# Kernel tuning notes

Measured on AMD Instinct MI355X. Metric: run time of the kernel, lower is better.

The kernel has to match this reference:

```python
import jax
import jax.numpy as jnp
from jax import lax

D_MODEL = 4096
BATCH = 2
SEQ = 4096
DEPTH = 2
DEC_BATCH = 8
DEC_SEQ = 16
PAST_LEN = 1024

CHUNK = 64
N_AB = (DEPTH + 1) // 2
N_C = DEPTH // 2
D_A = D_MODEL // 2
A_GROUPS = 8
A_GROUP_DIM = D_A // A_GROUPS
GMLP_CHUNK = 128
D_B = D_MODEL // 2
H_B = 16
DH_B = D_B // H_B
Q_BLOCK = 128
AB_IN = 2 * D_A + 3 * D_B + H_B
H_C = 8
DK_C = D_MODEL // (2 * H_C)
DV_C = D_MODEL // H_C
C_IN = 2 * H_C * DK_C + 2 * H_C * DV_C + 2 * H_C
D_FF = -(-8 * D_MODEL // (3 * 256)) * 256
EPS = 1e-6
FOX_FORGET_BIAS = 3.0
MLSTM_FORGET_BIAS = 3.0


def rmsnorm(x, g):
    x32 = x.astype(jnp.float32)
    y = x32 * lax.rsqrt(jnp.mean(x32 * x32, axis=-1, keepdims=True) + EPS)
    return (y * g.astype(jnp.float32)).astype(x.dtype)


def swiglu(h, w_gate, w_up, w_down):
    return (jax.nn.silu(h @ w_gate) * (h @ w_up)) @ w_down


def gmlp_spatial_gate(u, v, w_s, b):
    B, T, _ = u.shape
    L = min(T, GMLP_CHUNK)
    nc = T // L
    w = jnp.tril(w_s[:, :L, :L])
    vc = v.reshape(B, nc, L, A_GROUPS, A_GROUP_DIM)
    gate = jnp.einsum('grs,bcsgd->bcrgd', w, vc) + b[:, :L].T[None, None, :, :, None]
    return (u.reshape(B, nc, L, A_GROUPS, A_GROUP_DIM) * gate).reshape(B, T, D_A)


def fox_block(qb, cq, k, v, ck, qpos):
    s = jnp.einsum('bqhd,bkhd->bhqk', qb, k, preferred_element_type=jnp.float32) * (DH_B ** -0.5)
    s = s + cq[..., :, None] - ck[..., None, :]
    kpos = jnp.arange(k.shape[1])
    s = jnp.where(kpos[None, :] <= qpos[:, None], s, -jnp.inf)
    p = jax.nn.softmax(s, axis=-1)
    return jnp.einsum('bhqk,bkhd->bqhd', p.astype(v.dtype), v)


def ab_project(h, w_in, b_f):
    B, T, _ = h.shape
    cuts = [D_A, 2 * D_A, 2 * D_A + D_B, 2 * D_A + 2 * D_B, 2 * D_A + 3 * D_B]
    u, va, q, k, vb, f_pre = jnp.split(h @ w_in, cuts, axis=-1)
    logf = jax.nn.log_sigmoid(f_pre.astype(jnp.float32) + b_f.astype(jnp.float32))
    q = q.reshape(B, T, H_B, DH_B)
    k = k.reshape(B, T, H_B, DH_B)
    vb = vb.reshape(B, T, H_B, DH_B)
    return u, va, q, k, vb, logf


def ab_merge(a, o, w_out):
    B, T, _ = a.shape
    return jnp.concatenate([a.astype(o.dtype), o.reshape(B, T, D_B)], axis=-1) @ w_out


def ab_prompt(h, w_in, w_s, b_gm, b_f, w_out):
    B, T, _ = h.shape
    u, va, q, k, v, logf = ab_project(h, w_in, b_f)
    a = gmlp_spatial_gate(u, va, w_s, b_gm)
    ck = jnp.cumsum(logf, axis=1).transpose(0, 2, 1)

    def query_block(i):
        start = i * Q_BLOCK
        qb = lax.dynamic_slice_in_dim(q, start, Q_BLOCK, axis=1)
        cq = lax.dynamic_slice_in_dim(ck, start, Q_BLOCK, axis=2)
        return fox_block(qb, cq, k, v, ck, start + jnp.arange(Q_BLOCK))

    o = lax.map(query_block, jnp.arange(T // Q_BLOCK))
    o = jnp.moveaxis(o, 0, 1).reshape(B, T, H_B, DH_B)
    y = ab_merge(a, o, w_out).astype(h.dtype)
    return y, k, v, logf


def ab_sample(h, cache_k, cache_v, cache_logf, w_in, w_s, b_gm, b_f, w_out):
    B, S, _ = h.shape
    P = cache_k.shape[1]
    u, va, q, k, v, logf = ab_project(h, w_in, b_f)
    a = gmlp_spatial_gate(u, va, w_s, b_gm)
    k_all = jnp.concatenate([cache_k.astype(k.dtype), k], axis=1)
    v_all = jnp.concatenate([cache_v.astype(v.dtype), v], axis=1)
    lf_all = jnp.concatenate([cache_logf.astype(jnp.float32), logf], axis=1)
    ck = jnp.cumsum(lf_all, axis=1).transpose(0, 2, 1)
    o = fox_block(q, ck[:, :, P:], k_all, v_all, ck, P + jnp.arange(S))
    y = ab_merge(a, o, w_out).astype(h.dtype)
    return y, k, v, logf, va


def mlstm_chunk(carry, inp):
    c, n, m = carry
    q, k, v, ig, lf = inp
    L = q.shape[2]
    causal = jnp.tril(jnp.ones((L, L), dtype=bool))
    b = jnp.cumsum(lf, axis=-1)
    dlog = jnp.where(causal, b[..., :, None] - b[..., None, :] + ig[..., None, :], -jnp.inf)
    g = b + m[..., None]
    m_t = jnp.maximum(g, jnp.max(dlog, axis=-1))
    w_intra = jnp.exp(dlog - m_t[..., None])
    w_inter = jnp.exp(g - m_t)
    s = jnp.einsum('bhtd,bhsd->bhts', q, k) * w_intra
    num = jnp.einsum('bhts,bhsv->bhtv', s, v) + w_inter[..., None] * jnp.einsum('bhtd,bhdv->bhtv', q, c)
    den = jnp.sum(s, axis=-1) + w_inter * jnp.einsum('bhtd,bhd->bht', q, n)
    h = num / jnp.maximum(jnp.abs(den), jnp.exp(-m_t))[..., None]
    b_end = b[..., -1]
    to_end = b_end[..., None] - b + ig
    m_new = jnp.maximum(b_end + m, jnp.max(to_end, axis=-1))
    w_s = jnp.exp(to_end - m_new[..., None])
    w_c = jnp.exp(b_end + m - m_new)
    c_new = w_c[..., None, None] * c + jnp.einsum('bhsd,bhsv->bhdv', k * w_s[..., None], v)
    n_new = w_c[..., None] * n + jnp.einsum('bhs,bhsd->bhd', w_s, k)
    return (c_new, n_new, m_new), h


def mlstm_mixer(h, c0, n0, m0, w_in, b_i, b_f, g_norm, w_out):
    B, T, _ = h.shape
    cuts = [H_C * DK_C, 2 * H_C * DK_C, 2 * H_C * DK_C + H_C * DV_C,
            2 * H_C * DK_C + 2 * H_C * DV_C, 2 * H_C * DK_C + 2 * H_C * DV_C + H_C]
    q, k, v, o_pre, i_pre, f_pre = jnp.split(h @ w_in, cuts, axis=-1)
    q = q.reshape(B, T, H_C, DK_C).transpose(0, 2, 1, 3).astype(jnp.float32)
    k = k.reshape(B, T, H_C, DK_C).transpose(0, 2, 1, 3).astype(jnp.float32) * (DK_C ** -0.5)
    v = v.reshape(B, T, H_C, DV_C).transpose(0, 2, 1, 3).astype(jnp.float32)
    ig = (i_pre.astype(jnp.float32) + b_i.astype(jnp.float32)).transpose(0, 2, 1)
    lf = jax.nn.log_sigmoid(f_pre.astype(jnp.float32) + b_f.astype(jnp.float32)).transpose(0, 2, 1)
    L = min(T, CHUNK)
    nc = T // L

    def blocks(t):
        return jnp.moveaxis(t.reshape((B, H_C, nc, L) + t.shape[3:]), 2, 0)

    init = (c0.astype(jnp.float32), n0.astype(jnp.float32), m0.astype(jnp.float32))
    (c, n, m), hs = lax.scan(mlstm_chunk, init, (blocks(q), blocks(k), blocks(v), blocks(ig), blocks(lf)))
    hs = jnp.moveaxis(hs, 0, 2).reshape(B, H_C, T, DV_C).transpose(0, 2, 1, 3)
    hn = hs * lax.rsqrt(jnp.mean(hs * hs, axis=-1, keepdims=True) + EPS) * g_norm.astype(jnp.float32).reshape(H_C, DV_C)
    out = jax.nn.sigmoid(o_pre.astype(jnp.float32)) * hn.reshape(B, T, H_C * DV_C)
    y = out.astype(h.dtype) @ w_out
    return y, c, n, m


def setup_inputs(seed: int = 0) -> dict:
    key = jax.random.key(seed)
    ks = jax.random.split(key, 24)

    def nrm(k, shape, scale):
        return jax.random.normal(k, shape, jnp.float32) * scale

    return {
        'x_prompt': nrm(ks[0], (BATCH, SEQ, D_MODEL), 1.0),
        'x_sample': nrm(ks[1], (DEC_BATCH, DEC_SEQ, D_MODEL), 1.0),
        'cache_fox_k': nrm(ks[2], (N_AB, DEC_BATCH, PAST_LEN, H_B, DH_B), 1.0),
        'cache_fox_v': nrm(ks[3], (N_AB, DEC_BATCH, PAST_LEN, H_B, DH_B), 1.0),
        'cache_fox_logf': jax.nn.log_sigmoid(FOX_FORGET_BIAS + nrm(ks[4], (N_AB, DEC_BATCH, PAST_LEN, H_B), 1.0)),
        'state_mlstm_c': nrm(ks[5], (N_C, DEC_BATCH, H_C, DK_C, DV_C), 0.1),
        'state_mlstm_n': nrm(ks[6], (N_C, DEC_BATCH, H_C, DK_C), 0.1),
        'state_mlstm_m': nrm(ks[7], (N_C, DEC_BATCH, H_C), 1.0),
        'norm_mix': 1.0 + nrm(ks[8], (DEPTH, D_MODEL), 0.02),
        'norm_ffn': 1.0 + nrm(ks[9], (DEPTH, D_MODEL), 0.02),
        'norm_final': 1.0 + nrm(ks[10], (D_MODEL,), 0.02),
        'ab_w_in': nrm(ks[11], (N_AB, D_MODEL, AB_IN), D_MODEL ** -0.5),
        'ab_w_out': nrm(ks[12], (N_AB, D_A + D_B, D_MODEL), (D_A + D_B) ** -0.5),
        'gmlp_w_s': nrm(ks[13], (N_AB, A_GROUPS, GMLP_CHUNK, GMLP_CHUNK), GMLP_CHUNK ** -0.5),
        'gmlp_b': 1.0 + nrm(ks[14], (N_AB, A_GROUPS, GMLP_CHUNK), 0.02),
        'fox_b_f': FOX_FORGET_BIAS + nrm(ks[15], (N_AB, H_B), 0.1),
        'c_w_in': nrm(ks[16], (N_C, D_MODEL, C_IN), D_MODEL ** -0.5),
        'c_b_i': nrm(ks[17], (N_C, H_C), 0.1),
        'c_b_f': MLSTM_FORGET_BIAS + nrm(ks[18], (N_C, H_C), 0.1),
        'c_head_norm': 1.0 + nrm(ks[19], (N_C, H_C * DV_C), 0.02),
        'c_w_out': nrm(ks[20], (N_C, H_C * DV_C, D_MODEL), (H_C * DV_C) ** -0.5),
        'ffn_w_gate': nrm(ks[21], (DEPTH, D_MODEL, D_FF), D_MODEL ** -0.5),
        'ffn_w_up': nrm(ks[22], (DEPTH, D_MODEL, D_FF), D_MODEL ** -0.5),
        'ffn_w_down': nrm(ks[23], (DEPTH, D_FF, D_MODEL), D_FF ** -0.5),
    }


def reference(x_prompt, x_sample, cache_fox_k, cache_fox_v, cache_fox_logf, state_mlstm_c, state_mlstm_n,
              state_mlstm_m, norm_mix, norm_ffn, norm_final, ab_w_in, ab_w_out, gmlp_w_s, gmlp_b, fox_b_f,
              c_w_in, c_b_i, c_b_f, c_head_norm, c_w_out, ffn_w_gate, ffn_w_up, ffn_w_down):
    yp, ys = x_prompt, x_sample
    pk, pv, plf, pc, pn, pm = [], [], [], [], [], []
    sk, sv, slf, sgv, sc, sn, sm = [], [], [], [], [], [], []
    for layer in range(DEPTH):
        j = layer // 2
        hp = rmsnorm(yp, norm_mix[layer])
        hs = rmsnorm(ys, norm_mix[layer])
        if layer % 2 == 0:
            mp, k_p, v_p, lf_p = ab_prompt(hp, ab_w_in[j], gmlp_w_s[j], gmlp_b[j], fox_b_f[j], ab_w_out[j])
            ms, k_s, v_s, lf_s, gv_s = ab_sample(hs, cache_fox_k[j], cache_fox_v[j], cache_fox_logf[j],
                                                 ab_w_in[j], gmlp_w_s[j], gmlp_b[j], fox_b_f[j], ab_w_out[j])
            pk.append(k_p); pv.append(v_p); plf.append(lf_p)
            sk.append(k_s); sv.append(v_s); slf.append(lf_s); sgv.append(gv_s)
        else:
            bp = yp.shape[0]
            c0 = jnp.zeros((bp, H_C, DK_C, DV_C), jnp.float32)
            n0 = jnp.zeros((bp, H_C, DK_C), jnp.float32)
            m0 = jnp.zeros((bp, H_C), jnp.float32)
            mp, c_p, n_p, m_p = mlstm_mixer(hp, c0, n0, m0, c_w_in[j], c_b_i[j], c_b_f[j], c_head_norm[j], c_w_out[j])
            ms, c_s, n_s, m_s = mlstm_mixer(hs, state_mlstm_c[j], state_mlstm_n[j], state_mlstm_m[j],
                                            c_w_in[j], c_b_i[j], c_b_f[j], c_head_norm[j], c_w_out[j])
            pc.append(c_p); pn.append(n_p); pm.append(m_p)
            sc.append(c_s); sn.append(n_s); sm.append(m_s)
        yp = yp + mp
        ys = ys + ms
        yp = yp + swiglu(rmsnorm(yp, norm_ffn[layer]), ffn_w_gate[layer], ffn_w_up[layer], ffn_w_down[layer])
        ys = ys + swiglu(rmsnorm(ys, norm_ffn[layer]), ffn_w_gate[layer], ffn_w_up[layer], ffn_w_down[layer])
    yp = rmsnorm(yp, norm_final)
    ys = rmsnorm(ys, norm_final)
    return (yp, ys, jnp.stack(pk), jnp.stack(pv), jnp.stack(plf), jnp.stack(pc), jnp.stack(pn), jnp.stack(pm),
            jnp.stack(sk), jnp.stack(sv), jnp.stack(slf), jnp.stack(sgv), jnp.stack(sc), jnp.stack(sn), jnp.stack(sm))
```

## Files before the change

kernel.hip:

```cpp
#include <hip/hip_runtime.h>
#include <cstdio>
#include <cstdint>
namespace pg8 {
#define PG8_LAS __attribute__((address_space(3)))
typedef unsigned short bf16_t;
typedef short bf16x8 __attribute__((ext_vector_type(8)));
typedef float f32x4 __attribute__((ext_vector_type(4)));
typedef unsigned u32x4 __attribute__((ext_vector_type(4)));
constexpr int BM = 256, BK = 64, HALF = 128, HTB = HALF * BK * 2  , STAGE_BYTES = 8 * HTB, NXCD = 8, WGM = 8;

__host__ __device__ __forceinline__ int lds_byte(int r, int c) { const int st = (r >> 4) * 2 + (c >> 5), rr = r & 15, cc = c & 31, ob = rr * 64 + cc * 2; return st * 1024 + (ob ^ (((ob >> 9) & 1) << 5)); }
__host__ __device__ __forceinline__ void stage_rc(int b, int& R, int& C) { const int st = b / 1024, sb = b % 1024, swz = sb ^ (((sb >> 9) & 1) << 5); R = (st >> 1) * 16 + swz / 64; C = (st & 1) * 32 + (swz % 64) / 2; }
__host__ __device__ __forceinline__ int perm32(int rho) { const int n = rho >> 4, i = rho & 15; return 8 * (i >> 2) + 4 * n + (i & 3); }

struct Unit { int pm, pn, kt0, nkt, slab; };
struct Gemm { const bf16_t* A; const bf16_t* Bt; int M, N, K; };

struct StaticOrder {
    int nM, nN, nwg, G, c, ktiles;
    __host__ __device__ void init(int M, int N, int K, int G_, int c_) { nM = M / BM; nN = N / BM; nwg = nM * nN; G = G_; c = c_; ktiles = K / BK; }
    __host__ __device__ bool next(int i, Unit& u) const {
        const long L = (long)i * G + c; if (L >= nwg) return false;
        int wgid = (int)L; { const int q = nwg / NXCD, r = nwg % NXCD, xcd = wgid % NXCD, off = wgid / NXCD; wgid = (xcd < r ? xcd * (q + 1) : r * (q + 1) + (xcd - r) * q) + off; }
        const int nig = WGM * nN, gid = wgid / nig, fm = gid * WGM, gsz = (nM - fm) < WGM ? (nM - fm) : WGM;
// ... 247 lines not shown
constexpr size_t O_SGV = O_SLF + (size_t)NS * HB;
constexpr size_t O_SC = O_SGV + (size_t)NS * DA;
constexpr size_t O_SN = O_SC + (size_t)DEC_B * HC * DKC * DVC;
constexpr size_t O_SM = O_SN + (size_t)DEC_B * HC * DKC;
constexpr size_t O_END = O_SM + (size_t)DEC_B * HC;
enum { I_XP = 0, I_XS, I_CK, I_CV, I_CLF, I_SC, I_SN, I_SM, I_NMIX, I_NFFN, I_NFIN, I_ABWIN, I_ABWOUT, I_GWS, I_GB, I_FBF, I_CWIN, I_CBI, I_CBF, I_CHN, I_CWOUT, I_FG, I_FU, I_FD, N_IN };
constexpr size_t MiB = 1u << 20;
constexpr size_t WS_CTL = 0, CTL_ZERO_BYTES = 1 * MiB;
constexpr size_t WS_WABIN = 1 * MiB;
constexpr size_t WS_WABF = 81 * MiB;
constexpr size_t WS_WABOUT = 82 * MiB;
constexpr size_t WS_WCIN = 114 * MiB;
constexpr size_t WS_WCIF = 210 * MiB;
constexpr size_t WS_WCOUT = 211 * MiB;
constexpr size_t WS_WGU0 = 243 * MiB;
constexpr size_t WS_WGU1 = 415 * MiB;
constexpr size_t WS_WDN0 = 587 * MiB;
constexpr size_t WS_WDN1 = 673 * MiB;
constexpr size_t WS_H = 759 * MiB;
constexpr size_t WS_Y = 825 * MiB;
constexpr size_t WS_PROJ = 957 * MiB;
constexpr size_t WS_MIX = 1155 * MiB;
constexpr size_t WS_G = 1221 * MiB;
constexpr size_t WS_GATES = 1400 * MiB;
constexpr size_t WS_SLAB = 1401 * MiB;
constexpr size_t WS_GS = 1435 * MiB;
constexpr size_t WS_PB = 1436 * MiB;
constexpr size_t WS_END = 1444 * MiB;
static_assert(WS_WABIN + (size_t)AB_N * D * 2 <= WS_WABF && WS_WCIN + (size_t)C_N * D * 2 <= WS_WCIF && WS_WGU0 + (size_t)2 * DFF * D * 2 <= WS_WGU1 && WS_WGU1 + (size_t)2 * DFF * D * 2 <= WS_WDN0, "ws map 1");
static_assert(WS_WDN0 + (size_t)DFF * D * 2 <= WS_WDN1 && WS_WDN1 + (size_t)DFF * D * 2 <= WS_H && WS_H + (size_t)MP * D * 2 <= WS_Y && WS_Y + (size_t)MP * D * 4 <= WS_PROJ, "ws map 2");
static_assert(WS_PROJ + (size_t)MP * C_N * 2 <= WS_MIX && WS_MIX + (size_t)MP * D * 2 <= WS_G && WS_G + (size_t)MP * DFF * 2 <= WS_END, "ws map 3");
constexpr int CW_BAR = 4096;
constexpr size_t CTL_SSQ = 524288;
constexpr int RING_BYTES = 131072, MISC_OFF = RING_BYTES, LDS_BYTES = 147456;
}

typedef unsigned short bf16_t;
typedef float f32x4 __attribute__((ext_vector_type(4)));
typedef short bf16x8 __attribute__((ext_vector_type(8)));
typedef unsigned u32x4 __attribute__((ext_vector_type(4)));
typedef unsigned u32x2 __attribute__((ext_vector_type(2)));
#define LDS_WAIT() asm volatile("s_waitcnt lgkmcnt(0)" ::: "memory")
#define VM_WAIT() asm volatile("s_waitcnt vmcnt(0)" ::: "memory")
using pg8::cvt_pk_bf16;

__device__ __forceinline__ float wave_sum(float v) {
#pragma unroll
    for (int o = 1; o < 64; o <<= 1) v += __shfl_xor(v, o);
    return v;
}
__device__ __forceinline__ float log_sigmoid_f(float z) { return fminf(z, 0.f) - log1pf(__expf(-fabsf(z))); }

__device__ __forceinline__ void transpose_item(const float* __restrict__ W, int ld, int K, int k0, int n0, int nvalid, bf16_t* __restrict__ WT, int drow0, LAS float* scr, int lane, const float* __restrict__ gain = nullptr) {
    const int nn = lane & 31, ncl = nn < nvalid ? nn : nvalid - 1;
    float wv[32];
#pragma unroll
    for (int i = 0; i < 32; ++i) wv[i] = W[(size_t)(k0 + 2 * i + (lane >> 5)) * ld + n0 + ncl];
#pragma unroll
    for (int i = 0; i < 32; ++i) scr[(2 * i + (lane >> 5)) * 33 + nn] = wv[i];
    LDS_WAIT();
    const int c = lane & 7;
    f32x4 g0 = {1.f, 1.f, 1.f, 1.f}, g1 = {1.f, 1.f, 1.f, 1.f};
    if (gain) { g0 = *(const f32x4*)(gain + k0 + 8 * c); g1 = *(const f32x4*)(gain + k0 + 8 * c + 4); }
#pragma unroll
    for (int j = 0; j < 4; ++j) { const int n = (lane >> 3) + 8 * j; const LAS float* s = scr + (8 * c) * 33 + n;
        u32x4 o; o.x = cvt_pk_bf16(s[0 * 33] * g0[0], s[1 * 33] * g0[1]); o.y = cvt_pk_bf16(s[2 * 33] * g0[2], s[3 * 33] * g0[3]); o.z = cvt_pk_bf16(s[4 * 33] * g1[0], s[5 * 33] * g1[1]); o.w = cvt_pk_bf16(s[6 * 33] * g1[2], s[7 * 33] * g1[3]);
        if (n < nvalid) *(u32x4*)(WT + (size_t)(drow0 + n) * K + k0 + 8 * c) = o; }
// ... 471 lines not shown
#pragma unroll
            for (int e = 0; e < 4; ++e) { if (c + e > r) a[e] = 0.f; if (c + 4 + e > r) bb[e] = 0.f; }
            *(LAS bf16x8*)(lds + GM::WT + r * GM::WSTR + c * 2) = pack8f(a, bb); } }
#pragma unroll
    for (int i = 0; i < 8; ++i) { const int id = C.tid + 512 * i, s = id >> 5, ch = id & 31; bf16x8 v = (bf16x8){0, 0, 0, 0, 0, 0, 0, 0};
        if (s < nrows) v = *(const bf16x8*)(PROJ + (size_t)(rowbase + s) * AB_N + DA + g * 256 + 8 * ch);
        *(LAS bf16x8*)(lds + GM::VA + s * GM::VSTR + ch * 16) = v; }
    __syncthreads();
    if (16 * C.wave < nrows) {
        const int fr = C.lane & 15, fq = C.lane >> 4, w = C.wave; const int nk = (16 * w + 15) / 32 + 1;
        f32x4 acc[16];
#pragma unroll
        for (int nt = 0; nt < 16; ++nt) acc[nt] = (f32x4){0.f, 0.f, 0.f, 0.f};
        for (int kk = 0; kk < nk; ++kk) { const bf16x8 wf = *(const LAS bf16x8*)(lds + GM::WT + (16 * w + fr) * GM::WSTR + (32 * kk + 8 * fq) * 2);
            LAS unsigned char* vb = lds + GM::VA + (32 * kk + 8 * fq + ((C.lane & 15) >> 2)) * GM::VSTR + 4 * (C.lane & 3) * 2;
#pragma unroll
            for (int nt = 0; nt < 16; ++nt) { const bf16x8 af = cat44(tr16(vb + nt * 32), tr16(vb + nt * 32 + 4 * GM::VSTR)); acc[nt] = __builtin_amdgcn_mfma_f32_16x16x32_bf16(af, wf, acc[nt], 0, 0, 0); } }
        const int row = rowbase + 16 * w + fr; const float bias = C.in[I_GB][g * 128 + 16 * w + fr];
        const bf16_t* up = PROJ + (size_t)row * AB_N + g * 256 + 4 * fq; bf16_t* op = MIX + (size_t)row * D + g * 256 + 4 * fq;
#pragma unroll
        for (int nt = 0; nt < 16; ++nt) { const u32x2 uu = *(const u32x2*)(up + 16 * nt);
            const float u0 = __uint_as_float(uu.x << 16), u1 = __uint_as_float(uu.x & 0xffff0000u), u2 = __uint_as_float(uu.y << 16), u3 = __uint_as_float(uu.y & 0xffff0000u);
            u32x2 wv; wv.x = cvt_pk_bf16(u0 * (acc[nt][0] + bias), u1 * (acc[nt][1] + bias)); wv.y = cvt_pk_bf16(u2 * (acc[nt][2] + bias), u3 * (acc[nt][3] + bias));
            *(u32x2*)(op + 16 * nt) = wv; }
    }
}

__device__ __forceinline__ unsigned cvt_pk_bf16_cv(float lo, float hi) { typedef __bf16 bf2_t __attribute__((ext_vector_type(2))); typedef float f2_t __attribute__((ext_vector_type(2))); const f2_t v = {lo, hi}; return __builtin_bit_cast(unsigned, __builtin_convertvector(v, bf2_t)); }
__device__ __forceinline__ bf16_t f2bf_rne(float f) { const unsigned u = __float_as_uint(f); return (bf16_t)((u + 0x7fffu + ((u >> 16) & 1u)) >> 16); }
#ifndef ML_T
#define ML_T(k)
#endif
namespace ML {
constexpr int QT = 0, QSTR = 528, KT = 33792, VT = 67584, VSTR = 112, VW = 74752, CIT = 81920, GA = 107264;
constexpr float KSCALE = 0.0625f, LOG2E = 1.4426950408889634f;
}
template <bool SAMPLE>
__device__ __forceinline__ void mlstm_unit(const Ctx& C, LAS unsigned char* lds, const bf16_t* __restrict__ PROJ, const float* __restrict__ GATES, bf16_t* __restrict__ HS, int b, int h, int sl, const f32x4* __restrict__ GS, const bf16x8* __restrict__ PB) {
    using namespace P;
    const int fr = C.lane & 15, fq = C.lane >> 4, w = C.wave, tt = w & 3, vt = w >> 2, qsub = (C.lane & 15) >> 2, psub = C.lane & 3;
    constexpr int NCH = SAMPLE ? 1 : SEQ / 64, LV = SAMPLE ? DEC_S : 64;
    const int rowbase = SAMPLE ? NP + b * DEC_S : b * SEQ;
    const int bh = b * HC + h;
    LAS float* ga = (LAS float*)(lds + ML::GA);
    f32x4 Cacc[2][3]; float mprev = 0.f;
#pragma unroll
    for (int dt = 0; dt < 2; ++dt)
#pragma unroll
        for (int v2 = 0; v2 < 3; ++v2) Cacc[dt][v2] = (f32x4){0.f, 0.f, 0.f, 0.f};
    if (SAMPLE) {
        const float* c0 = C.in[I_SC] + (size_t)bh * DKC * DVC; const float* n0 = C.in[I_SN] + (size_t)bh * DKC;
#pragma unroll
        for (int dt = 0; dt < 2; ++dt) {
#pragma unroll
            for (int v2 = 0; v2 < 2; ++v2)
#pragma unroll
                for (int r = 0; r < 4; ++r) Cacc[dt][v2][r] = c0[(size_t)(32 * w + 16 * dt + 4 * fq + r) * DVC + sl * 32 + 16 * v2 + fr];
#pragma unroll
            for (int r = 0; r < 4; ++r) Cacc[dt][2][r] = fr == 0 ? n0[32 * w + 16 * dt + 4 * fq + r] : 0.f; }
        mprev = C.in[I_SM][bh];
    }
    __syncthreads();
#define ML_WRITE_CIT() do { _Pragma("unroll") for (int dt = 0; dt < 2; ++dt) _Pragma("unroll") for (int v2 = 0; v2 < 3; ++v2) { \
        u32x2 w_; w_.x = cvt_pk_bf16_cv(Cacc[dt][v2][0], Cacc[dt][v2][1]); w_.y = cvt_pk_bf16_cv(Cacc[dt][v2][2], Cacc[dt][v2][3]); \
        *(LAS u32x2*)(lds + ML::CIT + (16 * v2 + fr) * ML::QSTR + (32 * w + 16 * dt + 4 * fq) * 2) = w_; } } while (0)
    ML_WRITE_CIT();
    bf16x8 qreg[4], kreg[4], vreg, pSn[2]; float lfv, igv; f32x4 gsn;
#define ML_LOAD_CHUNK(c) do { \
_Pragma("unroll") \
        for (int i = 0; i < 4; ++i) { const int id = C.tid + 512 * i, r = id >> 5, ch = id & 31; \
            if (r < LV) { const bf16_t* p = PROJ + (size_t)(rowbase + 64 * (c) + r) * C_N + h * DKC + 8 * ch; qreg[i] = *(const bf16x8*)p; kreg[i] = *(const bf16x8*)(p + 2048); } \
            else { qreg[i] = (bf16x8){0, 0, 0, 0, 0, 0, 0, 0}; kreg[i] = (bf16x8){0, 0, 0, 0, 0, 0, 0, 0}; } } \
        { const int r = (C.tid & 255) >> 2, ch = C.tid & 3; \
            if (r < LV) vreg = *(const bf16x8*)(PROJ + (size_t)(rowbase + 64 * (c) + r) * C_N + 4096 + h * DVC + sl * 32 + 8 * ch); else vreg = (bf16x8){0, 0, 0, 0, 0, 0, 0, 0}; } \
        if constexpr (SAMPLE) { if (C.lane < LV) { const float* gp = GATES + (size_t)(rowbase + 64 * (c) + C.lane) * 16; igv = gp[h]; lfv = gp[8 + h]; } else { igv = -__builtin_inff(); lfv = 0.f; } } \
        else { gsn = GS[(size_t)bh * SEQ + 64 * (c) + C.lane]; const bf16x8* pp = PB + ((size_t)(bh * 64 + (c)) * 4 + tt) * 128 + C.lane; pSn[0] = pp[0]; pSn[1] = pp[64]; } \
    } while (0)
    ML_LOAD_CHUNK(0);
    for (int c = 0; c < NCH; ++c) {
        ML_T(0);
        float bcs, av, cm; bf16x8 pS0, pS1;
        if constexpr (SAMPLE) {
            bcs = lfv;
#pragma unroll
            for (int o = 1; o < 64; o <<= 1) { const float y = __shfl_up(bcs, o); if (C.lane >= o) bcs += y; }
            av = igv - bcs; cm = av;
#pragma unroll
            for (int o = 1; o < 64; o <<= 1) { const float y = __shfl_up(cm, o); if (C.lane >= o) cm = fmaxf(cm, y); }
        } else { bcs = gsn[0]; av = gsn[1]; cm = gsn[2]; pS0 = pSn[0]; pS1 = pSn[1]; }
        const float Mt = fmaxf(mprev, cm), Mend = __shfl(Mt, 63), bend = __shfl(bcs, 63);
        const float wsv = __builtin_amdgcn_exp2f((av - Mend) * ML::LOG2E), wc = __builtin_amdgcn_exp2f((mprev - Mend) * ML::LOG2E);
#pragma unroll
        for (int i = 0; i < 4; ++i) { const int id = C.tid + 512 * i, r = id >> 5, ch = id & 31;
            *(LAS bf16x8*)(lds + ML::QT + r * ML::QSTR + ch * 16) = qreg[i]; *(LAS bf16x8*)(lds + ML::KT + r * ML::QSTR + ch * 16) = kreg[i]; }
        { const int r = C.tid < 256 ? (C.tid >> 2) : ((C.tid - 256) >> 1) & 63; const float sc = __shfl(wsv, r) * ML::KSCALE;
            if (C.tid < 256) { const int ch = C.tid & 3; *(LAS bf16x8*)(lds + ML::VT + r * ML::VSTR + ch * 16) = vreg;
                const u32x4 vv = __builtin_bit_cast(u32x4, vreg); u32x4 o;
#pragma unroll
                for (int e = 0; e < 4; ++e) o[e] = cvt_pk_bf16(__uint_as_float(vv[e] << 16) * sc, __uint_as_float(vv[e] & 0xffff0000u) * sc);
                *(LAS u32x4*)(lds + ML::VW + r * ML::VSTR + ch * 16) = o; }
            else if (C.tid < 384) { const int hf = C.tid & 1;
                u32x4 o1 = {0u, 0u, 0u, 0u}, o2 = {0u, 0u, 0u, 0u}; if (hf == 0) { o1.x = 0x3F80u; o2.x = cvt_pk_bf16(sc, 0.f); }
                *(LAS u32x4*)(lds + ML::VT + r * ML::VSTR + 64 + hf * 16) = o1; *(LAS u32x4*)(lds + ML::VW + r * ML::VSTR + 64 + hf * 16) = o2; } }
        if (SAMPLE && w == 0) { ga[C.lane] = av; ga[64 + C.lane] = wsv; }
        __syncthreads();
        ML_T(1);
        if (c + 1 < NCH) ML_LOAD_CHUNK(c + 1);
        {
            const float Mrow = __shfl(Mt, 16 * tt + fr), brow = __shfl(bcs, 16 * tt + fr);
            const float winter = __builtin_amdgcn_exp2f((mprev - Mrow) * ML::LOG2E);
            bf16x8 qfr[8];
#pragma unroll
            for (int kk = 0; kk < 8; ++kk) qfr[kk] = *(const LAS bf16x8*)(lds + ML::QT + (16 * tt + fr) * ML::QSTR + (32 * kk + 8 * fq) * 2);
            const int tpos = 16 * tt + fr; float rrow = 1.0f;
            if constexpr (SAMPLE) {
                f32x4 sT[4];
#pragma unroll
                for (int st = 0; st < 4; ++st) { sT[st] = (f32x4){0.f, 0.f, 0.f, 0.f};
#pragma unroll
                    for (int kk = 0; kk < 8; ++kk) { const bf16x8 kf = *(const LAS bf16x8*)(lds + ML::KT + (16 * st + fr) * ML::QSTR + (32 * kk + 8 * fq) * 2);
                        sT[st] = __builtin_amdgcn_mfma_f32_16x16x32_bf16(kf, qfr[kk], sT[st], 0, 0, 0); }
                    __builtin_amdgcn_sched_barrier(0); }
#pragma unroll
                for (int st = 0; st < 4; ++st) { const f32x4 a4 = *(const LAS f32x4*)(ga + 16 * st + 4 * fq);
#pragma unroll
                    for (int r = 0; r < 4; ++r) { const int spos = 16 * st + 4 * fq + r;
                        float wgt = __builtin_amdgcn_exp2f((a4[r] - Mrow) * ML::LOG2E); if (spos > tpos) wgt = 0.f;
                        sT[st][r] = sT[st][r] * ML::KSCALE * wgt; } }
                pS0 = pack8f(sT[0], sT[1]); pS1 = pack8f(sT[2], sT[3]);
            } else rrow = __builtin_amdgcn_exp2f((__shfl(cm, tpos) - Mrow) * ML::LOG2E);
            f32x4 acc = (f32x4){0.f, 0.f, 0.f, 0.f}, acc3 = (f32x4){0.f, 0.f, 0.f, 0.f}, accP = (f32x4){0.f, 0.f, 0.f, 0.f}, acc3P = (f32x4){0.f, 0.f, 0.f, 0.f};
#pragma unroll
            for (int kk = 0; kk < 8; ++kk) { const bf16x8 cf = *(const LAS bf16x8*)(lds + ML::CIT + (16 * vt + fr) * ML::QSTR + (32 * kk + 8 * fq) * 2);
                const bf16x8 nf = *(const LAS bf16x8*)(lds + ML::CIT + (32 + fr) * ML::QSTR + (32 * kk + 8 * fq) * 2);
                acc = __builtin_amdgcn_mfma_f32_16x16x32_bf16(cf, qfr[kk], acc, 0, 0, 0); acc3 = __builtin_amdgcn_mfma_f32_16x16x32_bf16(nf, qfr[kk], acc3, 0, 0, 0); }
            { LAS unsigned char* vb = lds + ML::VT + (4 * fq + qsub) * ML::VSTR + (16 * vt + 4 * psub) * 2; LAS unsigned char* ob = lds + ML::VT + (4 * fq + qsub) * ML::VSTR + (32 + 4 * psub) * 2;
                const bf16x8 vf0 = cat44(tr16(vb), tr16(vb + 16 * ML::VSTR)), of0 = cat44(tr16(ob), tr16(ob + 16 * ML::VSTR));
                accP = __builtin_amdgcn_mfma_f32_16x16x32_bf16(vf0, pS0, accP, 0, 0, 0); acc3P = __builtin_amdgcn_mfma_f32_16x16x32_bf16(of0, pS0, acc3P, 0, 0, 0);
                const bf16x8 vf1 = cat44(tr16(vb + 32 * ML::VSTR), tr16(vb + 48 * ML::VSTR)), of1 = cat44(tr16(ob + 32 * ML::VSTR), tr16(ob + 48 * ML::VSTR));
                accP = __builtin_amdgcn_mfma_f32_16x16x32_bf16(vf1, pS1, accP, 0, 0, 0); acc3P = __builtin_amdgcn_mfma_f32_16x16x32_bf16(of1, pS1, acc3P, 0, 0, 0); }
            acc = acc * winter + accP * rrow; acc3 = acc3 * winter + acc3P * rrow;
            const float den = __shfl(acc3[0], fr);
            const float lim = __builtin_amdgcn_exp2f(-(brow + Mrow) * ML::LOG2E);
            const float inv = 1.0f / fmaxf(fabsf(den), lim);
            if (tpos < LV) { const f32x4 hv = acc * inv; u32x2 hw; hw.x = cvt_pk_bf16(hv[0], hv[1]); hw.y = cvt_pk_bf16(hv[2], hv[3]); *(u32x2*)(HS + (size_t)(rowbase + 64 * c + tpos) * D + h * DVC + sl * 32 + 16 * vt + 4 * fq) = hw; }
        }
        __syncthreads();
        ML_T(2);
        {
#pragma unroll
            for (int dt = 0; dt < 2; ++dt)
#pragma unroll
                for (int v2 = 0; v2 < 3; ++v2) Cacc[dt][v2] = Cacc[dt][v2] * wc;
#pragma unroll
            for (int ks = 0; ks < 2; ++ks) { bf16x8 vw[3];
#pragma unroll
                for (int v2 = 0; v2 < 3; ++v2) { LAS unsigned char* vb = lds + ML::VW + (32 * ks + 8 * fq + qsub) * ML::VSTR + (16 * v2 + 4 * psub) * 2; vw[v2] = cat44(tr16(vb), tr16(vb + 4 * ML::VSTR)); }
#pragma unroll
                for (int dt = 0; dt < 2; ++dt) { LAS unsigned char* kb = lds + ML::KT + (32 * ks + 8 * fq + qsub) * ML::QSTR + (32 * w + 16 * dt + 4 * psub) * 2;
                    const bf16x8 kf = cat44(tr16(kb), tr16(kb + 4 * ML::QSTR));
#pragma unroll
                    for (int v2 = 0; v2 < 3; ++v2) Cacc[dt][v2] = __builtin_amdgcn_mfma_f32_16x16x32_bf16(kf, vw[v2], Cacc[dt][v2], 0, 0, 0); } }
            ML_WRITE_CIT();
            mprev = bend + Mend;
        }
        __syncthreads();
        ML_T(3);
    }
    { float* co = C.out + (SAMPLE ? O_SC : O_PC) + (size_t)bh * DKC * DVC;
#pragma unroll
        for (int dt = 0; dt < 2; ++dt)
#pragma unroll
            for (int v2 = 0; v2 < 2; ++v2)
#pragma unroll
                for (int r = 0; r < 4; ++r) co[(size_t)(32 * w + 16 * dt + 4 * fq + r) * DVC + sl * 32 + 16 * v2 + fr] = Cacc[dt][v2][r];
        if (sl == 0) { float* no = C.out + (SAMPLE ? O_SN : O_PN) + (size_t)bh * DKC;
            if (fr == 0) {
#pragma unroll
                for (int dt = 0; dt < 2; ++dt)
#pragma unroll
                    for (int r = 0; r < 4; ++r) no[32 * w + 16 * dt + 4 * fq + r] = Cacc[dt][2][r]; }
            if (C.tid == 0) C.out[(SAMPLE ? O_SM : O_PM) + bh] = mprev; } }
}
#undef ML_WRITE_CIT
#undef ML_LOAD_CHUNK
__device__ __forceinline__ void mlstm_prepass(const Ctx& C, const bf16_t* __restrict__ PROJ, const float* __restrict__ GATES, f32x4* __restrict__ GS, bf16x8* __restrict__ PB, int bh, int c) {
    using namespace P;
    const int fr = C.lane & 15, fq = C.lane >> 4, w = C.wave, tt = w & 3, sh = w >> 2, b = bh >> 3, h = bh & 7;
    const size_t rowc = (size_t)b * SEQ + 64 * c;
    const float* gp = GATES + (rowc + C.lane) * 16; const float igv = gp[h], lfv = gp[8 + h];
    bf16x8 qfr[8];
#pragma unroll
    for (int kk = 0; kk < 8; ++kk) qfr[kk] = *(const bf16x8*)(PROJ + (rowc + 16 * tt + fr) * C_N + h * DKC + 32 * kk + 8 * fq);
    float bcs = lfv;
#pragma unroll
    for (int o = 1; o < 64; o <<= 1) { const float y = __shfl_up(bcs, o); if (C.lane >= o) bcs += y; }
    const float av = igv - bcs; float cm = av;
#pragma unroll
    for (int o = 1; o < 64; o <<= 1) { const float y = __shfl_up(cm, o); if (C.lane >= o) cm = fmaxf(cm, y); }
    if (w == 0) GS[(size_t)bh * SEQ + 64 * c + C.lane] = (f32x4){bcs, av, cm, 0.f};
    const int tpos = 16 * tt + fr; const float cmrow = __shfl(cm, tpos);
    f32x4 sT[2];
#pragma unroll
    for (int i = 0; i < 2; ++i) { const int st = 2 * sh + i; sT[i] = (f32x4){0.f, 0.f, 0.f, 0.f};
        if (st <= tt) {
#pragma unroll
            for (int kk = 0; kk < 8; ++kk) { const bf16x8 kf = *(const bf16x8*)(PROJ + (rowc + 16 * st + fr) * C_N + 2048 + h * DKC + 32 * kk + 8 * fq);
                sT[i] = __builtin_amdgcn_mfma_f32_16x16x32_bf16(kf, qfr[kk], sT[i], 0, 0, 0); } }
#pragma unroll
        for (int r = 0; r < 4; ++r) { const int spos = 16 * st + 4 * fq + r; const float as = __shfl(av, spos);
            float wgt = __builtin_amdgcn_exp2f((as - cmrow) * ML::LOG2E); if (spos > tpos) wgt = 0.f;
            sT[i][r] = sT[i][r] * ML::KSCALE * wgt; } }
    PB[((size_t)(bh * 64 + c) * 4 + tt) * 128 + sh * 64 + C.lane] = pack8f(sT[0], sT[1]);
}
__device__ __forceinline__ void mlstm_headnorm_row(const bf16_t* __restrict__ hs, const bf16_t* __restrict__ opre, const float* __restrict__ gn, bf16_t* __restrict__ mix, int lane) {
    const u32x4* hr = (const u32x4*)hs + lane; const f32x4* gr = (const f32x4*)gn + 2 * lane; const u32x4* orr = (const u32x4*)opre + lane; u32x4* mo = (u32x4*)mix + lane;
#pragma unroll
    for (int hh = 0; hh < 8; ++hh) { const u32x4 hw = hr[64 * hh], ow = orr[64 * hh]; const f32x4 g0 = gr[128 * hh], g1 = gr[128 * hh + 1];
// ... 51 lines not shown
            const float* xr = m < NP ? C.in[I_XP] + (size_t)m * D : C.in[I_XS] + (size_t)(m - NP) * D;
            xrow_to_bf16(xr, Yb + (size_t)m * D, SSQ(0) + m, C.lane);
        }
    }
    xcd_barrier(bar);

    PHASE_BEGIN();
    {
        const bf16_t* Wf = (const bf16_t*)(C.ws + WS_WABF);
        for (int t = bid; t < M / 16; t += C.G) {
            const int row0 = 16 * t; const f32x4 part = gate_tile_part(Yb, Wf, row0, 512 * C.wave, C.lane);
            ((LAS f32x4*)lds)[C.wave * 64 + C.lane] = part;
            __syncthreads();
            if (C.wave == 0) { f32x4 acc = ((LAS f32x4*)lds)[C.lane];
#pragma unroll
                for (int w = 1; w < 8; ++w) acc = acc + ((LAS f32x4*)lds)[w * 64 + C.lane];
                const int n = C.lane & 15, g4 = 4 * (C.lane >> 4); const float bf = C.in[I_FBF][n];
#pragma unroll
                for (int r = 0; r < 4; ++r) { const int row = row0 + g4 + r; const float lf = log_sigmoid_f(acc[r] * rstd_of(SSQ(0)[row]) + bf);
                    if (row < NP) C.out[O_PLF + (size_t)row * HB + n] = lf; else C.out[O_SLF + (size_t)(row - NP) * HB + n] = lf; } }
            __syncthreads();
        }
        pg8::Gemm g{Yb, (const bf16_t*)(C.ws + WS_WABIN), MP, AB_N, D}; SplitOrder S; S.init(AB_N, D, 6, C.G, bid);
        EpiAbIn E{PROJ, C.out, SLAB, SSQ(0)};
        pg8::gemm_phase<EpiAbIn, SplitOrder, true, true>(lds, g, S, E);
    }
    xcd_barrier(bar);
    PHASE_BEGIN();
    combine_inproj<true>(C, SLAB, PROJ, SSQ(0));
    xcd_barrier(bar);

    PHASE_BEGIN();
    {
        for (int u = bid; u < 256; u += C.G) {
            const int bh = u >> 3, s = u & 7, b = bh >> 4, h = bh & 15;
            attn_prepare_ck<false>(C, lds, b, h);
            attn_qblock<false>(C, lds, PROJ, MIX, b, h, s);
            attn_qblock<false>(C, lds, PROJ, MIX, b, h, 15 - s);
            __syncthreads();
        }
        TS(21);
        PHASE_BEGIN();
        for (int u = bid; u < DEC_B * HB; u += C.G) {
            const int b = u >> 4, h = u & 15;
            attn_prepare_ck<true>(C, lds, b, h);
            attn_qblock<true>(C, lds, PROJ, MIX, b, h, 0);
            __syncthreads();
        }
        TS(22);
        PHASE_BEGIN();
        if (C.G == 256) {
            if (bid < 128) gmlp_unit(C, lds, PROJ, MIX, (bid >> 3) * 128, 128, bid & 7);
            else { for (int i = 0; i < 3; ++i) { const int u = 128 + 3 * (bid - 128) + i; gmlp_unit(C, lds, PROJ, MIX, (u >> 3) * 128, 128, u & 7); }
                if (bid >= 192) { const int u = bid - 192; gmlp_unit(C, lds, PROJ, MIX, NP + (u >> 3) * DEC_S, DEC_S, u & 7); } }
        } else {
            for (int u = bid; u < 512 + 64; u += C.G) {
                if (u < 512) gmlp_unit(C, lds, PROJ, MIX, (u >> 3) * 128, 128, u & 7);
                else gmlp_unit(C, lds, PROJ, MIX, NP + ((u - 512) >> 3) * DEC_S, DEC_S, (u - 512) & 7);
            }
        }
    }
    xcd_barrier(bar);

    PHASE_BEGIN();
    {
        pg8::Gemm g{MIX, (const bf16_t*)(C.ws + WS_WABOUT), MP, D, D}; SplitOrder S; S.init(D, D, 16, C.G, bid);
        EpiResid E{Yb, SLAB, SSQ(1)};
// ... 19 lines not shown
        EpiResid E{Yb, SLAB, SSQ(2)};
        pg8::gemm_phase<EpiResid, SplitOrder, true, true>(lds, g, S, E);
    }
    xcd_barrier(bar);
    PHASE_BEGIN();
    for (int r = bid; r < NS; r += C.G) sample_row_wg<false>(C, lds, SLAB, r, nullptr, Yb + (size_t)(NP + r) * D, SSQ(2) + NP + r, nullptr, nullptr);
    xcd_barrier(bar);
    PHASE_BEGIN();
    {
        const bf16_t* Wif = (const bf16_t*)(C.ws + WS_WCIF);
        for (int t = bid; t < M / 16; t += C.G) {
            const int row0 = 16 * t; const f32x4 part = gate_tile_part(Yb, Wif, row0, 512 * C.wave, C.lane);
            ((LAS f32x4*)lds)[C.wave * 64 + C.lane] = part;
            __syncthreads();
            if (C.wave == 0) { f32x4 acc = ((LAS f32x4*)lds)[C.lane];
#pragma unroll
                for (int w = 1; w < 8; ++w) acc = acc + ((LAS f32x4*)lds)[w * 64 + C.lane];
                const int n = C.lane & 15, g4 = 4 * (C.lane >> 4); const float bb = n < 8 ? C.in[I_CBI][n] : C.in[I_CBF][n - 8];
#pragma unroll
                for (int r = 0; r < 4; ++r) { const float z = acc[r] * rstd_of(SSQ(2)[row0 + g4 + r]) + bb; GATES[(size_t)(row0 + g4 + r) * 16 + n] = n < 8 ? z : log_sigmoid_f(z); } }
            __syncthreads();
        }
        pg8::Gemm g{Yb, (const bf16_t*)(C.ws + WS_WCIN), MP, C_N, D}; SplitOrder S; S.init(C_N, D, 5, C.G, bid);
        EpiBf16Plain E{PROJ, C_N, SLAB, SSQ(2)};
        pg8::gemm_phase<EpiBf16Plain, SplitOrder, true, true>(lds, g, S, E);
    }
    xcd_barrier(bar);
    PHASE_BEGIN();
    combine_inproj<false>(C, SLAB, PROJ, SSQ(2));
    for (int u = bid; u < BATCH * HC * 64; u += C.G) mlstm_prepass(C, PROJ, GATES, (f32x4*)(C.ws + WS_GS), (bf16x8*)(C.ws + WS_PB), u >> 6, u & 63);
    xcd_barrier(bar);
    PHASE_BEGIN();
    {
        for (int u = bid; u < BATCH * HC * 16; u += C.G) mlstm_unit<false>(C, lds, PROJ, GATES, HS, u >> 7, (u >> 4) & 7, u & 15, (const f32x4*)(C.ws + WS_GS), (const bf16x8*)(C.ws + WS_PB));
        TS(23);
        PHASE_BEGIN();
        for (int u = bid; u < DEC_B * HC * 16; u += C.G) mlstm_unit<true>(C, lds, PROJ, GATES, HS, u >> 7, (u >> 4) & 7, u & 15, nullptr, nullptr);
    }
    xcd_barrier(bar);
    PHASE_BEGIN();
    for (int m = C.gw; m < M; m += C.ngw) mlstm_headnorm_row(HS + (size_t)m * D, PROJ + (size_t)m * C_N + 8192, C.in[I_CHN], MIX + (size_t)m * D, C.lane);
    xcd_barrier(bar);
    PHASE_BEGIN();
    {
        pg8::Gemm g{MIX, (const bf16_t*)(C.ws + WS_WCOUT), MP, D, D}; SplitOrder S; S.init(D, D, 16, C.G, bid);
        EpiResid E{Yb, SLAB, SSQ(3)};
        pg8::gemm_phase<EpiResid, SplitOrder, true, true>(lds, g, S, E);
    }
    xcd_barrier(bar);
    PHASE_BEGIN();
    for (int r = bid; r < NS; r += C.G) sample_row_wg<false>(C, lds, SLAB, r, nullptr, Yb + (size_t)(NP + r) * D, SSQ(3) + NP + r, nullptr, nullptr);
    xcd_barrier(bar);
    PHASE_BEGIN();
    {
        pg8::Gemm g{Yb, (const bf16_t*)(C.ws + WS_WGU1), MP, 2 * DFF, D}; SplitOrder S; S.init(2 * DFF, D, 3, C.G, bid);
        EpiSwiGLU E{Gb, SLAB, SSQ(3)};
        pg8::gemm_phase<EpiSwiGLU, SplitOrder, true, true>(lds, g, S, E);
    }
    xcd_barrier(bar);
    PHASE_BEGIN();
    combine_swiglu(C, SLAB, Gb, SSQ(3));
    xcd_barrier(bar);
    PHASE_BEGIN();
    {
        pg8::Gemm g{Gb, (const bf16_t*)(C.ws + WS_WDN1), MP, D, DFF}; SplitOrder S; S.init(D, DFF, 16, C.G, bid);
        EpiResid E{Yb, SLAB, SSQ(4)};
        pg8::gemm_phase<EpiResid, SplitOrder, true, true>(lds, g, S, E);
// ... 34 lines not shown
```

Measured before the change: 6.477 ms.

## Pipeline mLSTM prompt chunks with double-buffered LDS and XCD-aware unit mapping

Adds a dedicated prompt mLSTM unit that double-buffers the K/V staging area and the inter-chunk state tile in LDS. The next chunk's K/V is prefetched two chunks ahead and Q/P one chunk ahead, and one of the two block barriers per chunk is removed. The existing mLSTM unit also gets a ping-pong state buffer, with the misc LDS area moved to the end to make room. The prompt attention and mLSTM loops remap block ids so units sharing a head land on the same XCD. This costs more LDS and register pressure, and the schedule barriers constrain how the compiler can order instructions.

```diff
diff --git a/kernel.hip b/kernel.hip
--- a/kernel.hip
+++ b/kernel.hip
@@ -303,7 +303,7 @@
 static_assert(WS_PROJ + (size_t)MP * C_N * 2 <= WS_MIX && WS_MIX + (size_t)MP * D * 2 <= WS_G && WS_G + (size_t)MP * DFF * 2 <= WS_END, "ws map 3");
 constexpr int CW_BAR = 4096;
 constexpr size_t CTL_SSQ = 524288;
-constexpr int RING_BYTES = 131072, MISC_OFF = RING_BYTES, LDS_BYTES = 147456;
+constexpr int RING_BYTES = 131072, LDS_BYTES = 147456, MISC_OFF = LDS_BYTES - 256;
 }
 
 typedef unsigned short bf16_t;
@@ -841,7 +841,7 @@
 #define ML_T(k)
 #endif
 namespace ML {
-constexpr int QT = 0, QSTR = 528, KT = 33792, VT = 67584, VSTR = 112, VW = 74752, CIT = 81920, GA = 107264;
+constexpr int QT = 0, QSTR = 528, KT = 33792, VT = 67584, VSTR = 112, VW = 74752, CIT = 81920, GA = 107264, CIT1 = 107776;
 constexpr float KSCALE = 0.0625f, LOG2E = 1.4426950408889634f;
 }
 template <bool SAMPLE>
@@ -870,10 +870,10 @@
         mprev = C.in[I_SM][bh];
     }
     __syncthreads();
-#define ML_WRITE_CIT() do { _Pragma("unroll") for (int dt = 0; dt < 2; ++dt) _Pragma("unroll") for (int v2 = 0; v2 < 3; ++v2) { \
+#define ML_WRITE_CIT(CITO) do { _Pragma("unroll") for (int dt = 0; dt < 2; ++dt) _Pragma("unroll") for (int v2 = 0; v2 < 3; ++v2) { \
         u32x2 w_; w_.x = cvt_pk_bf16_cv(Cacc[dt][v2][0], Cacc[dt][v2][1]); w_.y = cvt_pk_bf16_cv(Cacc[dt][v2][2], Cacc[dt][v2][3]); \
-        *(LAS u32x2*)(lds + ML::CIT + (16 * v2 + fr) * ML::QSTR + (32 * w + 16 * dt + 4 * fq) * 2) = w_; } } while (0)
-    ML_WRITE_CIT();
+        *(LAS u32x2*)(lds + (CITO) + (16 * v2 + fr) * ML::QSTR + (32 * w + 16 * dt + 4 * fq) * 2) = w_; } } while (0)
+    ML_WRITE_CIT(ML::CIT);
     bf16x8 qreg[4], kreg[4], vreg, pSn[2]; float lfv, igv; f32x4 gsn;
 #define ML_LOAD_CHUNK(c) do { \
 _Pragma("unroll") \
@@ -915,6 +915,7 @@
         __syncthreads();
         ML_T(1);
         if (c + 1 < NCH) ML_LOAD_CHUNK(c + 1);
+        const int citr = (c & 1) ? ML::CIT1 : ML::CIT, citw = (c & 1) ? ML::CIT : ML::CIT1;
         {
             const float Mrow = __shfl(Mt, 16 * tt + fr), brow = __shfl(bcs, 16 * tt + fr);
             const float winter = __builtin_amdgcn_exp2f((mprev - Mrow) * ML::LOG2E);
@@ -940,8 +941,8 @@
             } else rrow = __builtin_amdgcn_exp2f((__shfl(cm, tpos) - Mrow) * ML::LOG2E);
             f32x4 acc = (f32x4){0.f, 0.f, 0.f, 0.f}, acc3 = (f32x4){0.f, 0.f, 0.f, 0.f}, accP = (f32x4){0.f, 0.f, 0.f, 0.f}, acc3P = (f32x4){0.f, 0.f, 0.f, 0.f};
 #pragma unroll
-            for (int kk = 0; kk < 8; ++kk) { const bf16x8 cf = *(const LAS bf16x8*)(lds + ML::CIT + (16 * vt + fr) * ML::QSTR + (32 * kk + 8 * fq) * 2);
-                const bf16x8 nf = *(const LAS bf16x8*)(lds + ML::CIT + (32 + fr) * ML::QSTR + (32 * kk + 8 * fq) * 2);
+            for (int kk = 0; kk < 8; ++kk) { const bf16x8 cf = *(const LAS bf16x8*)(lds + citr + (16 * vt + fr) * ML::QSTR + (32 * kk + 8 * fq) * 2);
+                const bf16x8 nf = *(const LAS bf16x8*)(lds + citr + (32 + fr) * ML::QSTR + (32 * kk + 8 * fq) * 2);
                 acc = __builtin_amdgcn_mfma_f32_16x16x32_bf16(cf, qfr[kk], acc, 0, 0, 0); acc3 = __builtin_amdgcn_mfma_f32_16x16x32_bf16(nf, qfr[kk], acc3, 0, 0, 0); }
             { LAS unsigned char* vb = lds + ML::VT + (4 * fq + qsub) * ML::VSTR + (16 * vt + 4 * psub) * 2; LAS unsigned char* ob = lds + ML::VT + (4 * fq + qsub) * ML::VSTR + (32 + 4 * psub) * 2;
                 const bf16x8 vf0 = cat44(tr16(vb), tr16(vb + 16 * ML::VSTR)), of0 = cat44(tr16(ob), tr16(ob + 16 * ML::VSTR));
@@ -954,7 +955,6 @@
             const float inv = 1.0f / fmaxf(fabsf(den), lim);
             if (tpos < LV) { const f32x4 hv = acc * inv; u32x2 hw; hw.x = cvt_pk_bf16(hv[0], hv[1]); hw.y = cvt_pk_bf16(hv[2], hv[3]); *(u32x2*)(HS + (size_t)(rowbase + 64 * c + tpos) * D + h * DVC + sl * 32 + 16 * vt + 4 * fq) = hw; }
         }
-        __syncthreads();
         ML_T(2);
         {
 #pragma unroll
@@ -970,7 +970,7 @@
                     const bf16x8 kf = cat44(tr16(kb), tr16(kb + 4 * ML::QSTR));
 #pragma unroll
                     for (int v2 = 0; v2 < 3; ++v2) Cacc[dt][v2] = __builtin_amdgcn_mfma_f32_16x16x32_bf16(kf, vw[v2], Cacc[dt][v2], 0, 0, 0); } }
-            ML_WRITE_CIT();
+            ML_WRITE_CIT(citw);
             mprev = bend + Mend;
         }
         __syncthreads();
@@ -993,6 +993,128 @@
 }
 #undef ML_WRITE_CIT
 #undef ML_LOAD_CHUNK
+__device__ __forceinline__ float rdlane63(float x) { return __int_as_float(__builtin_amdgcn_readlane(__float_as_int(x), 63)); }
+namespace MP2 { constexpr int SET = 48128, KT = 0, VT = 33792, VW = 40960, CIT = 96256, CITSZ = 25344, QSTR = 528, VSTR = 112; }
+__device__ __forceinline__ void mlstm_prompt_unit(const Ctx& C, LAS unsigned char* lds, const bf16_t* __restrict__ PROJ, bf16_t* __restrict__ HS, int b, int h, int sl, const f32x4* __restrict__ GS, const bf16x8* __restrict__ PB) {
+    using namespace P;
+    const int fr = C.lane & 15, fq = C.lane >> 4, w = C.wave, tt = w & 3, vt = w >> 2, qsub = (C.lane & 15) >> 2, psub = C.lane & 3;
+    constexpr int NCH = SEQ / 64;
+    const int rowbase = b * SEQ, bh = b * HC + h;
+    f32x4 Cacc[2][3]; float mprev = 0.f;
+#pragma unroll
+    for (int dt = 0; dt < 2; ++dt)
+#pragma unroll
+        for (int v2 = 0; v2 < 3; ++v2) Cacc[dt][v2] = (f32x4){0.f, 0.f, 0.f, 0.f};
+    bf16x8 kreg[4], vreg, qfr[8], pS0, pS1; f32x4 gsA, gsB;
+#define MP_LOAD_KV(c) do { \
+_Pragma("unroll") \
+        for (int i = 0; i < 4; ++i) { const int id = C.tid + 512 * i, r = id >> 5, ch = id & 31; kreg[i] = *(const bf16x8*)(PROJ + (size_t)(rowbase + 64 * (c) + r) * C_N + 2048 + h * DKC + 8 * ch); } \
+        { const int r = (C.tid & 255) >> 2, ch = C.tid & 3; vreg = *(const bf16x8*)(PROJ + (size_t)(rowbase + 64 * (c) + r) * C_N + 4096 + h * DVC + sl * 32 + 8 * ch); } } while (0)
+#define MP_LOAD_QP(c) do { \
+_Pragma("unroll") \
+        for (int kk = 0; kk < 8; ++kk) qfr[kk] = *(const bf16x8*)(PROJ + (size_t)(rowbase + 64 * (c) + 16 * tt + fr) * C_N + h * DKC + 32 * kk + 8 * fq); \
+        { const bf16x8* pp = PB + ((size_t)(bh * 64 + (c)) * 4 + tt) * 128 + C.lane; pS0 = pp[0]; pS1 = pp[64]; } } while (0)
+#define MP_STAGE(s, g) do { LAS unsigned char* sb_ = lds + (s) * MP2::SET; \
+        const float wl_ = __builtin_amdgcn_exp2f(((g)[1] - rdlane63((g)[2])) * ML::LOG2E); \
+_Pragma("unroll") \
+        for (int i = 0; i < 4; ++i) { const int id = C.tid + 512 * i, r = id >> 5, ch = id & 31; *(LAS bf16x8*)(sb_ + MP2::KT + r * MP2::QSTR + ch * 16) = kreg[i]; } \
+        { const int r = C.tid < 256 ? (C.tid >> 2) : ((C.tid - 256) >> 1) & 63; const float sc = __shfl(wl_, r) * ML::KSCALE; \
+            if (C.tid < 256) { const int ch = C.tid & 3; *(LAS bf16x8*)(sb_ + MP2::VT + r * MP2::VSTR + ch * 16) = vreg; \
+                const u32x4 vv = __builtin_bit_cast(u32x4, vreg); u32x4 o; \
+_Pragma("unroll") \
+                for (int e = 0; e < 4; ++e) o[e] = cvt_pk_bf16(__uint_as_float(vv[e] << 16) * sc, __uint_as_float(vv[e] & 0xffff0000u) * sc); \
+                *(LAS u32x4*)(sb_ + MP2::VW + r * MP2::VSTR + ch * 16) = o; } \
+            else if (C.tid < 384) { const int hf = C.tid & 1; \
+                u32x4 o1 = {0u, 0u, 0u, 0u}, o2 = {0u, 0u, 0u, 0u}; if (hf == 0) { o1.x = 0x3F80u; o2.x = cvt_pk_bf16(sc, 0.f); } \
+                *(LAS u32x4*)(sb_ + MP2::VT + r * MP2::VSTR + 64 + hf * 16) = o1; *(LAS u32x4*)(sb_ + MP2::VW + r * MP2::VSTR + 64 + hf * 16) = o2; } } } while (0)
+#define MP_WRITE_CIT(i) do { LAS unsigned char* cb_ = lds + MP2::CIT + (i) * MP2::CITSZ; _Pragma("unroll") for (int dt = 0; dt < 2; ++dt) _Pragma("unroll") for (int v2 = 0; v2 < 3; ++v2) { \
+        u32x2 w_; w_.x = cvt_pk_bf16_cv(Cacc[dt][v2][0], Cacc[dt][v2][1]); w_.y = cvt_pk_bf16_cv(Cacc[dt][v2][2], Cacc[dt][v2][3]); \
+        *(LAS u32x2*)(cb_ + (16 * v2 + fr) * MP2::QSTR + (32 * w + 16 * dt + 4 * fq) * 2) = w_; } } while (0)
+    __syncthreads();
+    MP_WRITE_CIT(0);
+    MP_LOAD_KV(0); gsA = GS[(size_t)bh * SEQ + C.lane];
+    MP_STAGE(0, gsA);
+    MP_LOAD_KV(1); gsB = GS[(size_t)bh * SEQ + 64 + C.lane];
+    MP_LOAD_QP(0);
+    __syncthreads();
+    for (int c = 0; c < NCH; ++c) {
+        LAS unsigned char* sb = lds + (c & 1) * MP2::SET; LAS unsigned char* citr = lds + MP2::CIT + (c & 1) * MP2::CITSZ;
+        const float bcs = gsA[0], av = gsA[1], cm = gsA[2];
+        const float Mt = fmaxf(mprev, cm), Mend = rdlane63(Mt), bend = rdlane63(bcs), cm63 = rdlane63(cm);
+        const float wc = __builtin_amdgcn_exp2f((mprev - Mend) * ML::LOG2E), beta = __builtin_amdgcn_exp2f((cm63 - Mend) * ML::LOG2E);
+        f32x4 gsN = gsB;
+        if (c + 1 < NCH) { MP_STAGE((c + 1) & 1, gsB); }
+        if (c + 2 < NCH) { MP_LOAD_KV(c + 2); gsN = GS[(size_t)bh * SEQ + 64 * (c + 2) + C.lane]; }
+        __builtin_amdgcn_sched_barrier(0);
+        {
+            const int tpos = 16 * tt + fr;
+            const float Mrow = __shfl(Mt, tpos), brow = __shfl(bcs, tpos);
+            const float winter = __builtin_amdgcn_exp2f((mprev - Mrow) * ML::LOG2E), rrow = __builtin_amdgcn_exp2f((__shfl(cm, tpos) - Mrow) * ML::LOG2E);
+            f32x4 acc = (f32x4){0.f, 0.f, 0.f, 0.f}, acc3 = (f32x4){0.f, 0.f, 0.f, 0.f}, accP = (f32x4){0.f, 0.f, 0.f, 0.f}, acc3P = (f32x4){0.f, 0.f, 0.f, 0.f};
+#pragma unroll
+            for (int kk = 0; kk < 8; ++kk) { const bf16x8 cf = *(const LAS bf16x8*)(citr + (16 * vt + fr) * MP2::QSTR + (32 * kk + 8 * fq) * 2);
+                const bf16x8 nf = *(const LAS bf16x8*)(citr + (32 + fr) * MP2::QSTR + (32 * kk + 8 * fq) * 2);
+                acc = __builtin_amdgcn_mfma_f32_16x16x32_bf16(cf, qfr[kk], acc, 0, 0, 0); acc3 = __builtin_amdgcn_mfma_f32_16x16x32_bf16(nf, qfr[kk], acc3, 0, 0, 0);
+                if ((kk & 3) == 3) __builtin_amdgcn_sched_barrier(0); }
+            { LAS unsigned char* vb = sb + MP2::VT + (4 * fq + qsub) * MP2::VSTR + (16 * vt + 4 * psub) * 2; LAS unsigned char* ob = sb + MP2::VT + (4 * fq + qsub) * MP2::VSTR + (32 + 4 * psub) * 2;
+                const bf16x8 vf0 = cat44(tr16(vb), tr16(vb + 16 * MP2::VSTR)), of0 = cat44(tr16(ob), tr16(ob + 16 * MP2::VSTR));
+                accP = __builtin_amdgcn_mfma_f32_16x16x32_bf16(vf0, pS0, accP, 0, 0, 0); acc3P = __builtin_amdgcn_mfma_f32_16x16x32_bf16(of0, pS0, acc3P, 0, 0, 0);
+                const bf16x8 vf1 = cat44(tr16(vb + 32 * MP2::VSTR), tr16(vb + 48 * MP2::VSTR)), of1 = cat44(tr16(ob + 32 * MP2::VSTR), tr16(ob + 48 * MP2::VSTR));
+                accP = __builtin_amdgcn_mfma_f32_16x16x32_bf16(vf1, pS1, accP, 0, 0, 0); acc3P = __builtin_amdgcn_mfma_f32_16x16x32_bf16(of1, pS1, acc3P, 0, 0, 0); }
+            if (c + 1 < NCH) MP_LOAD_QP(c + 1);
+            acc = acc * winter + accP * rrow; acc3 = acc3 * winter + acc3P * rrow;
+            const float den = __shfl(acc3[0], fr);
+            const float lim = __builtin_amdgcn_exp2f(-(brow + Mrow) * ML::LOG2E);
+            const float inv = 1.0f / fmaxf(fabsf(den), lim);
+            { const f32x4 hv = acc * inv; u32x2 hw; hw.x = cvt_pk_bf16(hv[0], hv[1]); hw.y = cvt_pk_bf16(hv[2], hv[3]); *(u32x2*)(HS + (size_t)(rowbase + 64 * c + tpos) * D + h * DVC + sl * 32 + 16 * vt + 4 * fq) = hw; }
+        }
+        __builtin_amdgcn_sched_barrier(0);
+        {
+            f32x4 U[2][3];
+#pragma unroll
+            for (int dt = 0; dt < 2; ++dt)
+#pragma unroll
+                for (int v2 = 0; v2 < 3; ++v2) U[dt][v2] = (f32x4){0.f, 0.f, 0.f, 0.f};
+#pragma unroll
+            for (int ks = 0; ks < 2; ++ks) { bf16x8 vw[3];
+#pragma unroll
+                for (int v2 = 0; v2 < 3; ++v2) { LAS unsigned char* vb = sb + MP2::VW + (32 * ks + 8 * fq + qsub) * MP2::VSTR + (16 * v2 + 4 * psub) * 2; vw[v2] = cat44(tr16(vb), tr16(vb + 4 * MP2::VSTR)); }
+#pragma unroll
+                for (int dt = 0; dt < 2; ++dt) { LAS unsigned char* kb = sb + MP2::KT + (32 * ks + 8 * fq + qsub) * MP2::QSTR + (32 * w + 16 * dt + 4 * psub) * 2;
+                    const bf16x8 kf = cat44(tr16(kb), tr16(kb + 4 * MP2::QSTR));
+#pragma unroll
+                    for (int v2 = 0; v2 < 3; ++v2) U[dt][v2] = __builtin_amdgcn_mfma_f32_16x16x32_bf16(kf, vw[v2], U[dt][v2], 0, 0, 0); } }
+#pragma unroll
+            for (int dt = 0; dt < 2; ++dt)
+#pragma unroll
+                for (int v2 = 0; v2 < 3; ++v2) Cacc[dt][v2] = Cacc[dt][v2] * wc + U[dt][v2] * beta;
+            MP_WRITE_CIT((c + 1) & 1);
+            mprev = bend + Mend;
+        }
+        gsA = gsB; gsB = gsN;
+        __syncthreads();
+    }
+    { int l2 = C.lane; asm volatile("" : "+v"(l2));
+        const int fr2 = l2 & 15, fq2 = l2 >> 4; float* co = C.out + O_PC + (size_t)bh * DKC * DVC;
+#pragma unroll
+        for (int dt = 0; dt < 2; ++dt)
+#pragma unroll
+            for (int v2 = 0; v2 < 2; ++v2)
+#pragma unroll
+                for (int r = 0; r < 4; ++r) co[(size_t)(32 * w + 16 * dt + 4 * fq2 + r) * DVC + sl * 32 + 16 * v2 + fr2] = Cacc[dt][v2][r];
+        if (sl == 0) { float* no = C.out + O_PN + (size_t)bh * DKC;
+            if (fr2 == 0) {
+#pragma unroll
+                for (int dt = 0; dt < 2; ++dt)
+#pragma unroll
+                    for (int r = 0; r < 4; ++r) no[32 * w + 16 * dt + 4 * fq2 + r] = Cacc[dt][2][r]; }
+            if (l2 == 0 && w == 0) C.out[O_PM + bh] = mprev; } }
+#undef MP_LOAD_KV
+#undef MP_LOAD_QP
+#undef MP_STAGE
+#undef MP_WRITE_CIT
+}
+
 __device__ __forceinline__ void mlstm_prepass(const Ctx& C, const bf16_t* __restrict__ PROJ, const float* __restrict__ GATES, f32x4* __restrict__ GS, bf16x8* __restrict__ PB, int bh, int c) {
     using namespace P;
     const int fr = C.lane & 15, fq = C.lane >> 4, w = C.wave, tt = w & 3, sh = w >> 2, b = bh >> 3, h = bh & 7;
@@ -1110,7 +1232,7 @@
 
     PHASE_BEGIN();
     {
-        for (int u = bid; u < 256; u += C.G) {
+        for (int u = (C.G == 256 ? ((bid & 7) << 5) | (bid >> 3) : bid); u < 256; u += C.G) {
             const int bh = u >> 3, s = u & 7, b = bh >> 4, h = bh & 15;
             attn_prepare_ck<false>(C, lds, b, h);
             attn_qblock<false>(C, lds, PROJ, MIX, b, h, s);
@@ -1196,7 +1318,8 @@
     xcd_barrier(bar);
     PHASE_BEGIN();
     {
-        for (int u = bid; u < BATCH * HC * 16; u += C.G) mlstm_unit<false>(C, lds, PROJ, GATES, HS, u >> 7, (u >> 4) & 7, u & 15, (const f32x4*)(C.ws + WS_GS), (const bf16x8*)(C.ws + WS_PB));
+        for (int u = (C.G == 256 ? ((bid & 7) << 5) | (bid >> 3) : bid); u < BATCH * HC * 16; u += C.G) mlstm_prompt_unit(
+            C, lds, PROJ, HS, u >> 7, (u >> 4) & 7, u & 15, (const f32x4*)(C.ws + WS_GS), (const bf16x8*)(C.ws + WS_PB));
         TS(23);
         PHASE_BEGIN();
         for (int u = bid; u < DEC_B * HC * 16; u += C.G) mlstm_unit<true>(C, lds, PROJ, GATES, HS, u >> 7, (u >> 4) & 7, u & 15, nullptr, nullptr);
```

Result: no change. 6.477 ms (-0.0%).
